# Optimization experiments

Hardware: AMD Instinct MI355X
Metric: run time of the kernel (lower is better)

Reference implementation:

```python
import math
import jax
import jax.numpy as jnp
from jax import lax

D_MODEL = 1024
BATCH = 8
SEQ = 2048
DEPTH = 4
DEC_BATCH = 128
DEC_SEQ = 4

N_MIXERS = 3
N_A = (DEPTH + 2) // 3
N_B = (DEPTH + 1) // 3
N_C = DEPTH // 3

D_FF = -(-8 * D_MODEL // (3 * 256)) * 256
NORM_EPS = 1e-6

HG_EXPAND = 128
HG_HEADS = D_MODEL // HG_EXPAND
HG_DK = HG_EXPAND
HG_DV = D_MODEL // HG_HEADS
HG_CHUNK = 64
HG_MIN_F = 1e-30

RW_HEAD = 64
RW_HEADS = D_MODEL // RW_HEAD
RW_DECAY_LORA = 64
RW_A_LORA = 64
RW_GATE_LORA = 128
RW_GN_EPS = 64e-5

MB_EXPAND = 2
MB_DI = MB_EXPAND * D_MODEL
MB_HEADDIM = 64
MB_HEADS = MB_DI // MB_HEADDIM
MB_GROUPS = 4
MB_DSTATE = 128
MB_CONV = 4
MB_CONV_DIM = MB_DI + 2 * MB_GROUPS * MB_DSTATE
MB_IN = 2 * MB_DI + 2 * MB_GROUPS * MB_DSTATE + MB_HEADS
MB_CHUNK = 128


F32 = jnp.float32


def _rmsnorm(x, g, eps=NORM_EPS):
    xf = x.astype(F32)
    y = xf * lax.rsqrt(jnp.mean(xf * xf, axis=-1, keepdims=True) + eps)
    return (y * g.astype(F32)).astype(x.dtype)


def _swiglu(h, w_gate, w_up, w_down):
    return (jax.nn.silu(h @ w_gate) * (h @ w_up)) @ w_down


def _to_chunks(a, c):
    b, t = a.shape[0], a.shape[1]
    return jnp.moveaxis(a.reshape((b, t // c, c) + a.shape[2:]), 1, 0)


def _from_chunks(a):
    a = jnp.moveaxis(a, 0, 1)
    return a.reshape((a.shape[0], a.shape[1] * a.shape[2]) + a.shape[3:])


def _masked_exp(tri, diff):
    return jnp.where(tri, jnp.exp(jnp.where(tri, diff, 0.0)), 0.0)


def _gla_chunk_scan(q, k, v, log_f, s0, c):
    tri = jnp.tril(jnp.ones((c, c), dtype=bool))[None, :, :, None, None]

    def step(s, inp):
        qc, kc, vc, lfc = inp
        g = jnp.cumsum(lfc, axis=1)
        o_inter = jnp.einsum('bihk,bhkv->bihv', qc * jnp.exp(g), s)
        decay = _masked_exp(tri, g[:, :, None] - g[:, None, :])
        att = jnp.einsum('bihk,bjhk,bijhk->bhij', qc, kc, decay)
        o_intra = jnp.einsum('bhij,bjhv->bihv', att, vc)
        g_last = g[:, -1]
        k_dec = kc * jnp.exp(g_last[:, None] - g)
        s_new = jnp.exp(g_last)[..., None] * s + jnp.einsum('bjhk,bjhv->bhkv', k_dec, vc)
        return s_new, o_inter + o_intra

    s, o = lax.scan(step, s0, (_to_chunks(q, c), _to_chunks(k, c), _to_chunks(v, c), _to_chunks(log_f, c)))
    return _from_chunks(o), s


def _hgrn2(h, s0, w_in, lb_logits, j, norm_g, w_out):
    b, t, _ = h.shape
    proj = (h @ w_in).astype(F32)
    q_r, f_r, i_r, g_r = jnp.split(proj, 4, axis=-1)
    sm = jax.nn.softmax(lb_logits.astype(F32), axis=0)
    lb = (jnp.cumsum(sm, axis=0) - sm[0])[j]
    f = lb + (1.0 - lb) * jax.nn.sigmoid(f_r)
    log_f = jnp.log(jnp.maximum(f, HG_MIN_F))
    k = (1.0 - lb) * jax.nn.sigmoid(-f_r)
    q = jax.nn.silu(q_r)
    hd = lambda a: a.reshape(b, t, HG_HEADS, -1)
    c = math.gcd(t, HG_CHUNK)
    o, s = _gla_chunk_scan(hd(q), hd(k), hd(i_r), hd(log_f), s0.astype(F32), c)
    o = _rmsnorm(o, norm_g) * jax.nn.silu(hd(g_r))
    y = o.reshape(b, t, D_MODEL).astype(h.dtype) @ w_out
    return y, s.astype(s0.dtype)


def _rwkv7(h, s0, shift0, mu, w_rkv, w0, w1, w2, a0, a1, a2, g1, g2, k_k, k_a, r_k,
           lnx_w, lnx_b, w_out):
    b, t, d = h.shape
    hf = h.astype(F32)
    prev = jnp.concatenate([shift0[:, None].astype(F32), hf[:, :-1]], axis=1)
    xx = prev - hf
    xs = hf[None] + xx[None] * mu[:, None, None, :].astype(F32)
    rkv = jnp.einsum('nbtd,nde->nbte', xs[:3], w_rkv)
    r, k, v = rkv[0], rkv[1], rkv[2]
    w_log = -jax.nn.softplus(-(w0 + jnp.tanh(xs[3] @ w1) @ w2)) - 0.5
    decay = jnp.exp(-jnp.exp(w_log))
    a = jax.nn.sigmoid(a0 + (xs[4] @ a1) @ a2)
    gate = jax.nn.sigmoid(xs[5] @ g1) @ g2
    hd = lambda z: z.reshape(b, t, RW_HEADS, RW_HEAD)
    kk = hd(k * k_k)
    kk = kk * lax.rsqrt(jnp.maximum(jnp.sum(kk * kk, axis=-1, keepdims=True), 1e-24))
    k = k * (1.0 + (a - 1.0) * k_a)
    r, k, v, decay, a = hd(r), hd(k), hd(v), hd(decay), hd(a)

    def step(s, inp):
        r_t, w_t, k_t, v_t, kk_t, a_t = inp
        sa = jnp.einsum('bhvk,bhk->bhv', s, -kk_t)
        s = (s * w_t[:, :, None, :] + sa[..., None] * (kk_t * a_t)[:, :, None, :]
             + v_t[..., None] * k_t[:, :, None, :])
        return s, jnp.einsum('bhvk,bhk->bhv', s, r_t)

    tm = lambda z: jnp.moveaxis(z, 1, 0)
    s, o = lax.scan(step, s0.astype(F32), (tm(r), tm(decay), tm(k), tm(v), tm(kk), tm(a)))
    o = jnp.moveaxis(o, 0, 1)
    mean = jnp.mean(o, axis=-1, keepdims=True)
    var = jnp.mean(jnp.square(o - mean), axis=-1, keepdims=True)
    o = ((o - mean) * lax.rsqrt(var + RW_GN_EPS)).reshape(b, t, d) * lnx_w + lnx_b
    bonus = jnp.sum(r * k * r_k, axis=-1, keepdims=True) * v
    o = (o + bonus.reshape(b, t, d)) * gate
    y = o.astype(h.dtype) @ w_out
    return y, s.astype(s0.dtype), hf[:, -1].astype(shift0.dtype)


def _ssd_chunk_scan(x, bm, cm, dt, da, s0, c):
    tri = jnp.tril(jnp.ones((c, c), dtype=bool))[None, :, :, None, None]

    def step(s, inp):
        xc, bc, cc, dtc, dac = inp
        cum = jnp.cumsum(dac, axis=1)
        seg = _masked_exp(tri, cum[:, :, None] - cum[:, None, :])
        cb = jnp.einsum('bign,bjgn->bijg', cc, bc)
        m = cb[..., None] * seg * dtc[:, None]
        y_intra = jnp.einsum('bijgh,bjghp->bighp', m, xc)
        y_inter = jnp.einsum('bign,bghpn->bighp', cc, s) * jnp.exp(cum)[..., None]
        last = cum[:, -1]
        wts = dtc * jnp.exp(last[:, None] - cum)
        s_new = jnp.exp(last)[..., None, None] * s + jnp.einsum('bjgn,bjgh,bjghp->bghpn', bc, wts, xc)
        return s_new, y_intra + y_inter

    s, y = lax.scan(step, s0, (_to_chunks(x, c), _to_chunks(bm, c), _to_chunks(cm, c),
                               _to_chunks(dt, c), _to_chunks(da, c)))
    return _from_chunks(y), s


def _mamba2(h, s0, conv0, w_in, conv_w, conv_b, dt_bias, a_log, d_skip, norm_g, w_out):
    b, t, _ = h.shape
    ng, hg, pd, ns = MB_GROUPS, MB_HEADS // MB_GROUPS, MB_HEADDIM, MB_DSTATE
    zxbcdt = (h @ w_in).astype(F32)
    z = zxbcdt[..., :MB_DI]
    xbc = zxbcdt[..., MB_DI:MB_DI + MB_CONV_DIM]
    dt_r = zxbcdt[..., MB_DI + MB_CONV_DIM:]
    xpad = jnp.concatenate([conv0.astype(F32), xbc], axis=1)
    conv = conv_b.astype(F32)
    for w in range(MB_CONV):
        conv = conv + xpad[:, w:w + t] * conv_w[w]
    xbc = jax.nn.silu(conv)
    xs = xbc[..., :MB_DI].reshape(b, t, ng, hg, pd)
    bm = xbc[..., MB_DI:MB_DI + ng * ns].reshape(b, t, ng, ns)
    cm = xbc[..., MB_DI + ng * ns:].reshape(b, t, ng, ns)
    dt = jax.nn.softplus(dt_r + dt_bias).reshape(b, t, ng, hg)
    da = dt * (-jnp.exp(a_log.astype(F32))).reshape(ng, hg)
    c = math.gcd(t, MB_CHUNK)
    y, s = _ssd_chunk_scan(xs, bm, cm, dt, da, s0.astype(F32).reshape(b, ng, hg, pd, ns), c)
    y = y + d_skip.reshape(ng, hg)[:, :, None] * xs
    y = y.reshape(b, t, MB_DI) * jax.nn.silu(z)
    yg = y.reshape(b, t, ng, -1)
    yg = yg * lax.rsqrt(jnp.mean(yg * yg, axis=-1, keepdims=True) + NORM_EPS)
    y = yg.reshape(b, t, MB_DI) * norm_g
    out = y.astype(h.dtype) @ w_out
    return (out, s.reshape(b, MB_HEADS, pd, ns).astype(s0.dtype),
            xpad[:, -(MB_CONV - 1):].astype(conv0.dtype))


def _trunk(x, st_hg, st_wkv, st_shift, st_ssm, st_conv, p):
    new_hg, new_wkv, new_shift, new_ssm, new_conv = [], [], [], [], []
    for i in range(DEPTH):
        j = i // N_MIXERS
        h = _rmsnorm(x, p['norm_mix'][i])
        if i % N_MIXERS == 0:
            out, s = _hgrn2(h, st_hg[j], p['hg_w_in'][j], p['hg_lb_logits'], j,
                            p['hg_norm'][j], p['hg_w_out'][j])
            new_hg.append(s)
        elif i % N_MIXERS == 1:
            out, s, sh = _rwkv7(h, st_wkv[j], st_shift[j], p['rw_mu'][j], p['rw_w_rkv'][j],
                                p['rw_w0'][j], p['rw_w1'][j], p['rw_w2'][j],
                                p['rw_a0'][j], p['rw_a1'][j], p['rw_a2'][j],
                                p['rw_g1'][j], p['rw_g2'][j], p['rw_k_k'][j], p['rw_k_a'][j],
                                p['rw_r_k'][j], p['rw_lnx_w'][j], p['rw_lnx_b'][j], p['rw_w_out'][j])
            new_wkv.append(s)
            new_shift.append(sh)
        else:
            out, s, cv = _mamba2(h, st_ssm[j], st_conv[j], p['mb_w_in'][j], p['mb_conv_w'][j],
                                 p['mb_conv_b'][j], p['mb_dt_bias'][j], p['mb_A_log'][j],
                                 p['mb_D'][j], p['mb_norm'][j], p['mb_w_out'][j])
            new_ssm.append(s)
            new_conv.append(cv)
        x = x + out
        x = x + _swiglu(_rmsnorm(x, p['norm_ffn'][i]), p['ffn_w_gate'][i], p['ffn_w_up'][i],
                        p['ffn_w_down'][i])
    y = _rmsnorm(x, p['norm_final'])
    return (y, jnp.stack(new_hg), jnp.stack(new_wkv), jnp.stack(new_shift),
            jnp.stack(new_ssm), jnp.stack(new_conv))


def setup_inputs(seed: int = 0) -> dict:
    key = jax.random.key(seed)
    ks = iter(jax.random.split(key, 64))
    nrm = lambda shape, scale: scale * jax.random.normal(next(ks), shape, F32)
    D = D_MODEL
    inp = {}
    inp['x_prompt'] = nrm((BATCH, SEQ, D), 1.0)
    inp['x_sample'] = nrm((DEC_BATCH, DEC_SEQ, D), 1.0)
    inp['state_hgrn'] = nrm((N_A, DEC_BATCH, HG_HEADS, HG_DK, HG_DV), 0.5)
# ... rest of the reference not shown
```

## Files before the change

### kernel.hip

```cpp
#include <hip/hip_runtime.h>
#include <hip/hip_cooperative_groups.h>
#include <cstdio>
namespace cg = cooperative_groups;

#define LAS __attribute__((address_space(3)))
typedef unsigned short bf16_t;
typedef short bf16x8 __attribute__((ext_vector_type(8)));
typedef float f32x4 __attribute__((ext_vector_type(4)));
typedef float f32x2 __attribute__((ext_vector_type(2)));
typedef unsigned u32x4 __attribute__((ext_vector_type(4)));
typedef unsigned u32x2 __attribute__((ext_vector_type(2)));

constexpr int NT = 16896, NP = 16384, D = 1024, DFF = 2816;
constexpr float NORM_EPS = 1e-6f;
constexpr size_t O_HGP = 17301504, O_HGS = 19398656, O_WKVP = 52953088, O_WKVS = 53477376, O_SHP = 61865984, O_SHS = 61874176,
                 O_SSMP = 62005248, O_SSMS = 64102400, O_CVP = 97656832, O_CVS = 97730560;
constexpr size_t MiB = 1048576;
constexpr size_t WS_WB = 1 * MiB;
constexpr size_t W_GU = 0, W_GU_SZ = (size_t)5632 * 1024, W_D = W_GU + 4 * W_GU_SZ, W_D_SZ = (size_t)1024 * 2816, W_HGIN = W_D + 4 * W_D_SZ, W_HGIN_SZ = (size_t)4096 * 1024,
                 W_HGOUT = W_HGIN + 2 * W_HGIN_SZ, W_HGOUT_SZ = (size_t)1024 * 1024, W_RWIN = W_HGOUT + 2 * W_HGOUT_SZ, W_RWL2 = W_RWIN + (size_t)3328 * 2048,
                 W_RWOUT = W_RWL2 + (size_t)3072 * 256, W_MBIN = W_RWOUT + (size_t)1024 * 1024, W_MBOUT = W_MBIN + (size_t)5376 * 1024, W_END = W_MBOUT + (size_t)1024 * 2048;
static_assert(W_END * 2 <= 117 * MiB, "weights");
constexpr size_t WS_B0 = 119 * MiB, WS_B1 = WS_B0 + 66 * MiB, WS_B2 = WS_B1 + 99 * MiB, WS_B3 = WS_B2 + 66 * MiB, WS_B4 = WS_B3 + 99 * MiB, WS_END = WS_B4 + 3 * MiB;
constexpr int LDS_BYTES = 147456;

struct Params { const float* in[41]; float* out; unsigned char* ws; };
typedef const Params __attribute__((address_space(4))) * KParams;
__device__ __forceinline__ const Params& getp() { KParams k = (KParams)__builtin_amdgcn_kernarg_segment_ptr(); asm volatile("" : "+s"(k)); return *(const Params*)k; }

__device__ __forceinline__ int tidx() { int t = threadIdx.x; asm volatile("" : "+v"(t)); return t; }
__device__ __forceinline__ unsigned cvt_pk_bf16(float lo, float hi) { unsigned r; asm volatile("v_cvt_pk_bf16_f32 %0, %1, %2" : "=v"(r) : "v"(lo), "v"(hi)); return r; }
__device__ __forceinline__ float bflo(unsigned w) { return __uint_as_float(w << 16); }
__device__ __forceinline__ float bfhi(unsigned w) { return __uint_as_float(w & 0xffff0000u); }
__device__ __forceinline__ float sigmoidf_(float x) { return 1.0f / (1.0f + __expf(-x)); }
__device__ __forceinline__ float siluf_(float x) { return x * sigmoidf_(x); }
__device__ __forceinline__ float softplusf_(float x) { return fmaxf(x, 0.f) + log1pf(__expf(-fabsf(x))); }
template <int CTRL> __device__ __forceinline__ float dppf(float x) { return __int_as_float(__builtin_amdgcn_update_dpp(0, __float_as_int(x), CTRL, 0xf, 0xf, true)); }
__device__ __forceinline__ float red4(float x) { x += dppf<0xB1>(x); x += dppf<0x4E>(x); return x; }
__device__ __forceinline__ float red8(float x) { x = red4(x); x += dppf<0x141>(x); return x; }
__device__ __forceinline__ float red16(float x) { x = red8(x); x += dppf<0x140>(x); return x; }
__device__ __forceinline__ float red64(float x) { x = red16(x); x += __shfl_xor(x, 16); x += __shfl_xor(x, 32); return x; }
__device__ __forceinline__ f32x4 ld4(const float* p) { return *(const f32x4*)p; }

namespace pg8 {
constexpr int BM = 256, BK = 64, HALF = 128, HTB = HALF * BK * 2, NXCD = 8, WGM = 8;
__device__ __forceinline__ int lds_byte(int r, int c) { const int st = (r >> 4) * 2 + (c >> 5), rr = r & 15, cc = c & 31, ob = rr * 64 + cc * 2; return st * 1024 + (ob ^ (((ob >> 9) & 1) << 5)); }
__device__ __forceinline__ void stage_rc(int b, int& R, int& C) { const int st = b / 1024, sb = b % 1024, swz = sb ^ (((sb >> 9) & 1) << 5); R = (st >> 1) * 16 + swz / 64; C = (st & 1) * 32 + (swz % 64) / 2; }
struct Unit { int pm, pn, k0, nt, split; };
struct Gemm { const bf16_t* A; const bf16_t* Bt; int K; };
struct Sched {
    int nM, nN, nwg, G, c, ntF, nTail, tailPm0, tbase;
    __device__ __forceinline__ void init(int nM_, int nN_, int G_, int c_, int K, int tailRows  ) {
        nM = nM_; nN = nN_; nwg = nM * nN; G = G_; c = c_; ntF = K / BK; tbase = tailRows * nN; nTail = tbase * (K / 256); tailPm0 = nM_;
    }
    __device__ __forceinline__ bool next(int i, Unit& u) const {
        long L = (long)i * G + c;
        if (L < nwg) {
            int wgid = (int)L; { const int q = nwg / NXCD, r = nwg % NXCD, xcd = wgid % NXCD, off = wgid / NXCD; wgid = (xcd < r ? xcd * (q + 1) : r * (q + 1) + (xcd - r) * q) + off; }
            const int nig = WGM * nN, gid = wgid / nig, fm = gid * WGM, gsz = (nM - fm) < WGM ? (nM - fm) : WGM;
            u.pm = fm + ((wgid % nig) % gsz); u.pn = (wgid % nig) / gsz; u.k0 = 0; u.nt = ntF; u.split = 0; return true;
        }
        L -= nwg;
        if (L >= nTail) return false;
        const int ub = (int)L % tbase, s = (int)L / tbase;
        u.pm = tailPm0 + ub / nN; u.pn = ub % nN; u.k0 = s * 256; u.nt = 4; u.split = 1; return true;
    }
};

template <class Epi>
__device__ __forceinline__ void gemm_phase(LAS unsigned char* lds, const Gemm g, const Sched& S, const Epi& E) {
    const int tid = tidx(), wid = __builtin_amdgcn_readfirstlane(tid >> 6), lane = tid & 63, wr = wid >> 2, wc = wid & 3, fr = lane & 15, fq = lane >> 4;
    const int K = g.K;
    unsigned voffA[2];
#pragma unroll
    for (int i = 0; i < 2; ++i) { int R, C; stage_rc(tid * 16 + i * 8192, R, C); voffA[i] = (unsigned)(R * K + C) * 2u; }
    const size_t kstep = (size_t)(BK * 2);
    const size_t hstep = (size_t)HALF * K * 2;
    const size_t tstep = 2 * hstep;
    const unsigned ldsw = (unsigned)wid * 1024u;
    const int aoff = lds_byte(wr * 64 + fr, fq * 8), boff = lds_byte(wc * 32 + fr, fq * 8);
#define PG8_SA(b, h) (((b) * 2 + (h)) * HTB)
#define PG8_SB(b, h) ((4 + (b) * 2 + (h)) * HTB)
#define PG8_STAGE(bufoff, gbase, voff) do { _Pragma("unroll") for (int _i = 0; _i < 2; ++_i) \
        __builtin_amdgcn_global_load_lds((const unsigned*)((const char*)(gbase) + (voff)[_i]), (LAS unsigned*)(lds + (bufoff) + ldsw + _i * 8192), 16, 0, 0); } while (0)
#define PG8_LDA(dst, b, h) do { _Pragma("unroll") for (int m = 0; m < 4; ++m) _Pragma("unroll") for (int k = 0; k < 2; ++k) dst[m][k] = *(const LAS bf16x8*)(lds + PG8_SA(b, h) + aoff + m * 2048 + k * 1024); } while (0)
#define PG8_LDB(dst, b, h) do { _Pragma("unroll") for (int n = 0; n < 2; ++n) _Pragma("unroll") for (int k = 0; k < 2; ++k) dst[n][k] = *(const LAS bf16x8*)(lds + PG8_SB(b, h) + boff + n * 2048 + k * 1024); } while (0)
#define PG8_MMA(ai, bj, At, Bt) do { __builtin_amdgcn_s_setprio(1); _Pragma("unroll") for (int m = 0; m < 4; ++m) _Pragma("unroll") for (int n = 0; n < 2; ++n) _Pragma("unroll") for (int k = 0; k < 2; ++k) \
        acc[ai][bj][m][n] = __builtin_amdgcn_mfma_f32_16x16x32_bf16(Bt[n][k], At[m][k], acc[ai][bj][m][n], 0, 0, 0); __builtin_amdgcn_s_setprio(0); } while (0)
#define PG8_WAIT_V(n) asm volatile("s_waitcnt vmcnt(" #n ")" ::: "memory")
#define PG8_WAIT_L(n) asm volatile("s_waitcnt lgkmcnt(" #n ")" ::: "memory")
#define PG8_BAR __builtin_amdgcn_s_barrier()
#define PG8_SCHED __builtin_amdgcn_sched_barrier(0)
    Unit cur, nxt; int ui = 0;
    if (!S.next(0, cur)) return;
    f32x4 acc[2][2][4][2];
#pragma unroll
    for (int a = 0; a < 2; ++a)
#pragma unroll
        for (int b = 0; b < 2; ++b)
#pragma unroll
            for (int m = 0; m < 4; ++m)
#pragma unroll
                for (int n = 0; n < 2; ++n) acc[a][b][m][n] = (f32x4){0.f, 0.f, 0.f, 0.f};
    bf16x8 At[4][2], B0[2][2], B1[2][2];
    const char* cA = (const char*)g.A + (size_t)cur.pm * tstep + (size_t)cur.k0 * 2; const char* cB = (const char*)g.Bt + (size_t)cur.pn * tstep + (size_t)cur.k0 * 2;
    int nt = cur.nt;
    PG8_STAGE(PG8_SB(0, 0), cB, voffA); PG8_STAGE(PG8_SA(0, 0), cA, voffA); PG8_STAGE(PG8_SB(0, 1), cB + hstep, voffA); PG8_STAGE(PG8_SA(0, 1), cA + hstep, voffA);
    if (wr == 1) PG8_BAR;
    PG8_WAIT_V(4); PG8_BAR;
    PG8_STAGE(PG8_SB(1, 0), cB + kstep, voffA); PG8_STAGE(PG8_SA(1, 0), cA + kstep, voffA); PG8_STAGE(PG8_SB(1, 1), cB + hstep + kstep, voffA);
    PG8_WAIT_V(6); PG8_BAR;
    for (;;) {
        const bool has_next = S.next(ui + 1, nxt);
        const char* nA = has_next ? (const char*)g.A + (size_t)nxt.pm * tstep + (size_t)nxt.k0 * 2 : cA; const char* nB = has_next ? (const char*)g.Bt + (size_t)nxt.pn * tstep + (size_t)nxt.k0 * 2 : cB;
        for (int t = 0; t < nt; t += 2) {
            const bool last = (t == nt - 2);
            const char* a1 = cA + (size_t)(t + 1) * kstep;
            const char* a2 = last ? nA : cA + (size_t)(t + 2) * kstep; const char* b2 = last ? nB : cB + (size_t)(t + 2) * kstep;
            const char* a3 = a2 + kstep; const char* b3 = b2 + kstep;
            PG8_LDB(B0, 0, 0); PG8_SCHED; PG8_LDA(At, 0, 0); PG8_STAGE(PG8_SA(1, 1), a1 + hstep, voffA);
            PG8_WAIT_L(8); PG8_BAR; PG8_WAIT_L(0); PG8_MMA(0, 0, At, B0); PG8_BAR; PG8_SCHED;
            PG8_LDB(B1, 0, 1); PG8_STAGE(PG8_SB(0, 0), b2, voffA);
            PG8_BAR; PG8_WAIT_L(0); PG8_MMA(0, 1, At, B1); PG8_BAR;
            PG8_LDA(At, 0, 1); PG8_STAGE(PG8_SA(0, 0), a2, voffA);
            PG8_BAR; PG8_WAIT_L(0); PG8_MMA(1, 0, At, B0); PG8_BAR; PG8_SCHED;
            PG8_STAGE(PG8_SB(0, 1), b2 + hstep, voffA);
            PG8_WAIT_V(6); PG8_BAR; PG8_MMA(1, 1, At, B1); PG8_BAR;
            PG8_LDB(B0, 1, 0); PG8_SCHED; PG8_LDA(At, 1, 0); PG8_STAGE(PG8_SA(0, 1), a2 + hstep, voffA);
            PG8_WAIT_L(8); PG8_BAR; PG8_WAIT_L(0); PG8_MMA(0, 0, At, B0); PG8_BAR; PG8_SCHED;
            PG8_LDB(B1, 1, 1); PG8_STAGE(PG8_SB(1, 0), b3, voffA);
            PG8_BAR; PG8_WAIT_L(0); PG8_MMA(0, 1, At, B1); PG8_BAR;
            PG8_LDA(At, 1, 1); PG8_STAGE(PG8_SA(1, 0), a3, voffA);
            PG8_BAR; PG8_WAIT_L(0); PG8_MMA(1, 0, At, B0); PG8_BAR; PG8_SCHED;
            PG8_STAGE(PG8_SB(1, 1), b3 + hstep, voffA);
            PG8_WAIT_V(6); PG8_BAR; PG8_MMA(1, 1, At, B1); PG8_BAR;
        }
        E(acc, cur, wr, wc, fr, fq);
        if (!has_next) break;
#pragma unroll
        for (int a = 0; a < 2; ++a)
#pragma unroll
            for (int b = 0; b < 2; ++b)
#pragma unroll
                for (int m = 0; m < 4; ++m)
#pragma unroll
                    for (int n = 0; n < 2; ++n) acc[a][b][m][n] = (f32x4){0.f, 0.f, 0.f, 0.f};
        cur = nxt; cA = nA; cB = nB; nt = cur.nt; ++ui;
    }
    PG8_WAIT_V(0);
    if (wr == 0) PG8_BAR;
    PG8_BAR;
#undef PG8_SA
#undef PG8_SB
#undef PG8_STAGE
#undef PG8_LDA
#undef PG8_LDB
#undef PG8_MMA
#undef PG8_WAIT_V
#undef PG8_WAIT_L
#undef PG8_BAR
#undef PG8_SCHED
}
}

enum { EP_HG_IN = 0, EP_RW_IN, EP_RW_L2, EP_MB_IN, EP_RES, EP_FFN };
struct EpiArgs { void* p0; void* p1; void* p2; void* p3; const float* c0; const float* c1; int j; };
template <int MODE> struct Epi {
    EpiArgs a;
    __device__ __forceinline__ void st_bf4(bf16_t* p, f32x4 v) const { u32x2 w; w.x = cvt_pk_bf16(v[0], v[1]); w.y = cvt_pk_bf16(v[2], v[3]); *(u32x2*)p = w; }
    __device__ __forceinline__ void emit(int row, int col, f32x4 v, const pg8::Unit& u) const {
        if constexpr (MODE == EP_HG_IN) {
            const int seg = u.pn >> 2, cs = col & 1023;
            if (seg == 0) { f32x4 o; for (int i = 0; i < 4; ++i) o[i] = siluf_(v[i]); st_bf4((bf16_t*)a.p0 + (size_t)row * 1024 + cs, o); }
            else if (seg == 1) {
                f32x4 o;
                if (a.j) { const f32x4 l0 = ld4(a.c0 + cs), l1 = ld4(a.c0 + 1024 + cs);
                    for (int i = 0; i < 4; ++i) { const float lb = 1.0f / (1.0f + __expf(l0[i] - l1[i])); o[i] = lb + (1.0f - lb) * sigmoidf_(v[i]); } }
                else { for (int i = 0; i < 4; ++i) o[i] = sigmoidf_(v[i]); }
                *(f32x4*)((float*)a.p1 + (size_t)row * 1024 + cs) = o; }
            else if (seg == 2) { st_bf4((bf16_t*)a.p2 + (size_t)row * 1024 + cs, v); }
            else { f32x4 o; for (int i = 0; i < 4; ++i) o[i] = siluf_(v[i]); st_bf4((bf16_t*)a.p3 + (size_t)row * 1024 + cs, o); }
        } else if constexpr (MODE == EP_RW_IN) {
            if (u.pn < 12) st_bf4((bf16_t*)a.p0 + (size_t)row * 3072 + col, v);
            else { const int cs = col - 3072; f32x4 o;
                if (cs < 64) { for (int i = 0; i < 4; ++i) o[i] = tanhf(v[i]); } else if (cs < 128) o = v; else { for (int i = 0; i < 4; ++i) o[i] = sigmoidf_(v[i]); }
                st_bf4((bf16_t*)a.p1 + (size_t)row * 256 + cs, o); }
        } else if constexpr (MODE == EP_RW_L2) {
            const int seg = u.pn >> 2, cs = col & 1023;
            if (seg == 0) { const f32x4 w0 = ld4(a.c0 + cs); f32x4 o;
                for (int i = 0; i < 4; ++i) { const float wl = -softplusf_(-(w0[i] + v[i])) - 0.5f; o[i] = __expf(-__expf(wl)); }
                *(f32x4*)((float*)a.p0 + (size_t)row * 1024 + cs) = o; }
            else if (seg == 1) { const f32x4 a0 = ld4(a.c1 + cs); f32x4 o; for (int i = 0; i < 4; ++i) o[i] = sigmoidf_(a0[i] + v[i]); st_bf4((bf16_t*)a.p1 + (size_t)row * 1024 + cs, o); }
            else st_bf4((bf16_t*)a.p2 + (size_t)row * 1024 + cs, v);
        } else if constexpr (MODE == EP_MB_IN) {
            if (u.pn < 8) { f32x4 o; for (int i = 0; i < 4; ++i) o[i] = siluf_(v[i]); st_bf4((bf16_t*)a.p0 + (size_t)row * 2048 + col, o); }
// ... 274 lines not shown
                    o0 = red16(o0); o1 = red16(o1);
                    if (c == 0) *(LAS f32x2*)(o_s + t * 32 + vr0) = (f32x2){o0, o1};
                }
            }
            __syncthreads();
#pragma unroll
            for (int r = 0; r < 2; ++r) { const int idx = tid + 512 * r, tok = idx >> 5, vl = idx & 31;
                if (tok < ntok) O[(size_t)(row0 + t0 + tok) * 1024 + h * 64 + half * 32 + vl] = o_s[tok * 32 + vl]; }
        }
        if (w < 4) { *(f32x4*)(So + (size_t)(half * 32 + vr0) * 64 + 4 * c) = S0r; *(f32x4*)(So + (size_t)(half * 32 + vr0 + 1) * 64 + 4 * c) = S1r; }
    }
}
__device__ __forceinline__ void rwkv_post(const Params& p) {
    const float* O = (const float*)(p.ws + WS_B0); const bf16_t* RKV = (const bf16_t*)(p.ws + WS_B1); const bf16_t* GATE = (const bf16_t*)(p.ws + WS_B3) + (size_t)NT * 1024;
    const float* RHO = (const float*)(p.ws + WS_B4); bf16_t* A2 = (bf16_t*)(p.ws + WS_B2);
    const int tid_ = tidx(), lane = tid_ & 63, gw = blockIdx.x * 8 + (tid_ >> 6), nw = gridDim.x * 8;
    for (int m = gw; m < NT; m += nw) {
        const size_t off = (size_t)m * 1024 + lane * 16;
        f32x4 o[4]; float s = 0.f;
#pragma unroll
        for (int i = 0; i < 4; ++i) { o[i] = ld4(O + off + 4 * i); s += o[i][0] + o[i][1] + o[i][2] + o[i][3]; }
        s = red4(s); const float mean = s * (1.0f / 64.0f); float q = 0.f;
#pragma unroll
        for (int i = 0; i < 4; ++i) { o[i] = o[i] - mean; q += o[i][0] * o[i][0] + o[i][1] * o[i][1] + o[i][2] * o[i][2] + o[i][3] * o[i][3]; }
        q = red4(q); const float rstd = rsqrtf(q * (1.0f / 64.0f) + 64e-5f);
        const float rho = RHO[(size_t)m * 16 + (lane >> 2)];
        const u32x4 v0 = *(const u32x4*)(RKV + (size_t)m * 3072 + 2048 + lane * 16), v1 = *(const u32x4*)(RKV + (size_t)m * 3072 + 2048 + lane * 16 + 8);
        const u32x4 g0 = *(const u32x4*)(GATE + off), g1 = *(const u32x4*)(GATE + off + 8);
        const float vf[16] = {bflo(v0.x), bfhi(v0.x), bflo(v0.y), bfhi(v0.y), bflo(v0.z), bfhi(v0.z), bflo(v0.w), bfhi(v0.w), bflo(v1.x), bfhi(v1.x), bflo(v1.y), bfhi(v1.y), bflo(v1.z), bfhi(v1.z), bflo(v1.w), bfhi(v1.w)};
        const float gf[16] = {bflo(g0.x), bfhi(g0.x), bflo(g0.y), bfhi(g0.y), bflo(g0.z), bfhi(g0.z), bflo(g0.w), bfhi(g0.w), bflo(g1.x), bfhi(g1.x), bflo(g1.y), bfhi(g1.y), bflo(g1.z), bfhi(g1.z), bflo(g1.w), bfhi(g1.w)};
        float r[16];
#pragma unroll
        for (int i = 0; i < 4; ++i) { const f32x4 lw = ld4(p.in[30] + lane * 16 + 4 * i), lb = ld4(p.in[31] + lane * 16 + 4 * i);
#pragma unroll
            for (int qq = 0; qq < 4; ++qq) r[4 * i + qq] = (o[i][qq] * rstd * lw[qq] + lb[qq] + rho * vf[4 * i + qq]) * gf[4 * i + qq]; }
        u32x4 w0, w1; w0.x = cvt_pk_bf16(r[0], r[1]); w0.y = cvt_pk_bf16(r[2], r[3]); w0.z = cvt_pk_bf16(r[4], r[5]); w0.w = cvt_pk_bf16(r[6], r[7]);
        w1.x = cvt_pk_bf16(r[8], r[9]); w1.y = cvt_pk_bf16(r[10], r[11]); w1.z = cvt_pk_bf16(r[12], r[13]); w1.w = cvt_pk_bf16(r[14], r[15]);
        *(u32x4*)(A2 + off) = w0; *(u32x4*)(A2 + off + 8) = w1;
    }
}

__device__ __forceinline__ void mamba_scan(const Params& p, LAS unsigned char* lds) {
    const bf16_t* XBC = (const bf16_t*)(p.ws + WS_B1); const float* DT = (const float*)(p.ws + WS_B4); bf16_t* Y = (bf16_t*)(p.ws + WS_B3);
    const int tid = tidx(), w = tid >> 6, l = tid & 63, G = gridDim.x;
    for (size_t i = (size_t)blockIdx.x * 512 + tid; i < (size_t)136 * 3 * 384; i += (size_t)G * 512) {
        const int c8 = (int)(i % 384), rr = (int)((i / 384) % 3), sq = (int)(i / (384 * 3));
        const size_t m = sq < 8 ? (size_t)sq * 2048 + 2045 + rr : (size_t)NP + (size_t)(sq - 8) * 4 + 1 + rr;
        float* dst = sq < 8 ? p.out + O_CVP + ((size_t)sq * 3 + rr) * 3072 + c8 * 8 : p.out + O_CVS + ((size_t)(sq - 8) * 3 + rr) * 3072 + c8 * 8;
        const u32x4 x = *(const u32x4*)(XBC + m * 3072 + c8 * 8);
        *(f32x4*)dst = (f32x4){bflo(x.x), bfhi(x.x), bflo(x.y), bfhi(x.y)}; *(f32x4*)(dst + 4) = (f32x4){bflo(x.z), bfhi(x.z), bflo(x.w), bfhi(x.w)};
    }
    LAS float* raw_s = (LAS float*)lds;
    LAS float* xd_s = raw_s + 19 * 320;
    LAS float* x_s = xd_s + 16 * 64;
    LAS float* B_s = x_s + 16 * 64;
    LAS float* C_s = B_s + 16 * 128;
    LAS float* dt_s = C_s + 16 * 128;
    LAS float* yp_s = dt_s + 32;
    const int pl = l >> 2, nlo = l & 3, p0 = 4 * pl, n0 = 16 * w + 4 * nlo;
    for (int task = blockIdx.x; task < 256 + 4096; task += G) {
        int b, hd, T, row0; const float* S0; float* So; const float* cv0;
        if (task < 256) { b = task >> 5; hd = task & 31; T = 2048; row0 = b * 2048; S0 = nullptr; cv0 = nullptr; So = p.out + O_SSMP + ((size_t)b * 32 + hd) * 8192; }
        else { const int u = task - 256; b = u >> 5; hd = u & 31; T = 4; row0 = NP + b * 4; S0 = p.in[5] + ((size_t)b * 32 + hd) * 8192; cv0 = p.in[6] + (size_t)b * 3 * 3072; So = p.out + O_SSMS + ((size_t)b * 32 + hd) * 8192; }
        const int grp = hd >> 3;
        const float Aneg = -__expf(p.in[37][hd]), Dsk = p.in[38][hd];
        int gch = 0; float cw0 = 0.f, cw1 = 0.f, cw2 = 0.f, cw3 = 0.f, cbias = 0.f;
        if (tid < 320) { gch = tid < 64 ? hd * 64 + tid : (tid < 192 ? 2048 + grp * 128 + (tid - 64) : 2560 + grp * 128 + (tid - 192));
            cw0 = p.in[34][gch]; cw1 = p.in[34][3072 + gch]; cw2 = p.in[34][2 * 3072 + gch]; cw3 = p.in[34][3 * 3072 + gch]; cbias = p.in[35][gch]; }
        f32x4 hs[4];
#pragma unroll
        for (int jj = 0; jj < 4; ++jj) hs[jj] = S0 ? ld4(S0 + (size_t)(p0 + jj) * 128 + n0) : (f32x4){0.f, 0.f, 0.f, 0.f};
        const int nb = (T + 15) >> 4;
        u32x4 pre[2]; float pdt = 0.f;
        auto loadb = [&](int bt) {
            const int t0 = bt * 16, ntok = min(16, T - t0);
#pragma unroll
            for (int r = 0; r < 2; ++r) { const int gi = tid + 512 * r; if (gi < 760) { const int rr = gi / 40, c8 = gi % 40, tt = t0 - 3 + rr, lc = c8 * 8;
                    const int gc = lc < 64 ? hd * 64 + lc : (lc < 192 ? 2048 + grp * 128 + (lc - 64) : 2560 + grp * 128 + (lc - 192));
                    if (tt >= 0 && tt < t0 + ntok) pre[r] = *(const u32x4*)(XBC + (size_t)(row0 + tt) * 3072 + gc); } }
            if (tid < ntok) pdt = DT[(size_t)(row0 + t0 + tid) * 32 + hd];
        };
        loadb(0);
        for (int bt = 0; bt < nb; ++bt) {
            const int t0 = bt * 16, ntok = min(16, T - t0);
            __syncthreads();
#pragma unroll
            for (int r = 0; r < 2; ++r) { const int gi = tid + 512 * r; if (gi < 760) { const int rr = gi / 40, c8 = gi % 40, tt = t0 - 3 + rr, lc = c8 * 8;
                    f32x4 a = (f32x4){0.f, 0.f, 0.f, 0.f}, c = a;
                    if (tt >= 0) { if (tt < t0 + ntok) { const u32x4 x = pre[r]; a = (f32x4){bflo(x.x), bfhi(x.x), bflo(x.y), bfhi(x.y)}; c = (f32x4){bflo(x.z), bfhi(x.z), bflo(x.w), bfhi(x.w)}; } }
                    else if (cv0) { const int gc = lc < 64 ? hd * 64 + lc : (lc < 192 ? 2048 + grp * 128 + (lc - 64) : 2560 + grp * 128 + (lc - 192));
                        a = ld4(cv0 + (size_t)(3 + tt) * 3072 + gc); c = ld4(cv0 + (size_t)(3 + tt) * 3072 + gc + 4); }
                    *(LAS f32x4*)(raw_s + rr * 320 + lc) = a; *(LAS f32x4*)(raw_s + rr * 320 + lc + 4) = c; } }
            if (tid < ntok) { dt_s[tid] = pdt; dt_s[16 + tid] = __expf(pdt * Aneg); }
            __syncthreads();
            if (bt + 1 < nb) loadb(bt + 1);
            if (tid < 320) {
                float r0 = raw_s[0 * 320 + tid], r1 = raw_s[1 * 320 + tid], r2 = raw_s[2 * 320 + tid];
                for (int t = 0; t < ntok; ++t) {
                    const float r3 = raw_s[(t + 3) * 320 + tid];
                    const float cv = cbias + r0 * cw0 + r1 * cw1 + r2 * cw2 + r3 * cw3;
                    const float val = siluf_(cv);
                    if (tid < 64) { x_s[t * 64 + tid] = val; xd_s[t * 64 + tid] = val * dt_s[t]; }
                    else if (tid < 192) B_s[t * 128 + tid - 64] = val; else C_s[t * 128 + tid - 192] = val;
                    r0 = r1; r1 = r2; r2 = r3;
                }
            }
            __syncthreads();
            for (int t = 0; t < ntok; ++t) {
                const f32x4 B4 = *(const LAS f32x4*)(B_s + t * 128 + n0), C4 = *(const LAS f32x4*)(C_s + t * 128 + n0), xd = *(const LAS f32x4*)(xd_s + t * 64 + p0);
                const float dA = dt_s[16 + t];
                f32x4 y;
#pragma unroll
                for (int jj = 0; jj < 4; ++jj) { hs[jj] = hs[jj] * dA + xd[jj] * B4; const f32x4 pr = hs[jj] * C4; y[jj] = red4((pr[0] + pr[1]) + (pr[2] + pr[3])); }
                if (nlo == 0) *(LAS f32x4*)(yp_s + (t * 8 + w) * 64 + p0) = y;
            }
            __syncthreads();
#pragma unroll
            for (int r = 0; r < 2; ++r) { const int idx = tid + 512 * r, tok = idx >> 6, pp = idx & 63;
                if (tok < ntok) { float s = Dsk * x_s[tok * 64 + pp];
#pragma unroll
                    for (int ww = 0; ww < 8; ++ww) s += yp_s[(tok * 8 + ww) * 64 + pp];
                    Y[(size_t)(row0 + t0 + tok) * 2048 + hd * 64 + pp] = (bf16_t)(cvt_pk_bf16(s, 0.f) & 0xffffu); } }
        }
#pragma unroll
        for (int jj = 0; jj < 4; ++jj) *(f32x4*)(So + (size_t)(p0 + jj) * 128 + n0) = hs[jj];
    }
}
__device__ __forceinline__ void mamba_post(const Params& p) {
    const bf16_t* Y = (const bf16_t*)(p.ws + WS_B3); const bf16_t* Z = (const bf16_t*)(p.ws + WS_B2); bf16_t* A2 = (bf16_t*)(p.ws + WS_B1);
    const int tid_ = tidx(), lane = tid_ & 63, gw = blockIdx.x * 8 + (tid_ >> 6), nw = gridDim.x * 8;
    for (int m = gw; m < NT; m += nw) {
        const size_t off = (size_t)m * 2048 + lane * 32;
        float v[32]; float ss = 0.f;
#pragma unroll
        for (int i = 0; i < 4; ++i) { const u32x4 y = *(const u32x4*)(Y + off + 8 * i), z = *(const u32x4*)(Z + off + 8 * i);
            v[8 * i + 0] = bflo(y.x) * bflo(z.x); v[8 * i + 1] = bfhi(y.x) * bfhi(z.x); v[8 * i + 2] = bflo(y.y) * bflo(z.y); v[8 * i + 3] = bfhi(y.y) * bfhi(z.y);
            v[8 * i + 4] = bflo(y.z) * bflo(z.z); v[8 * i + 5] = bfhi(y.z) * bfhi(z.z); v[8 * i + 6] = bflo(y.w) * bflo(z.w); v[8 * i + 7] = bfhi(y.w) * bfhi(z.w); }
#pragma unroll
        for (int i = 0; i < 32; ++i) ss += v[i] * v[i];
        ss = red16(ss);
        const float rstd = rsqrtf(ss * (1.0f / 512.0f) + NORM_EPS);
#pragma unroll
        for (int i = 0; i < 4; ++i) { const f32x4 g0 = ld4(p.in[39] + lane * 32 + 8 * i), g1 = ld4(p.in[39] + lane * 32 + 8 * i + 4); u32x4 o;
            o.x = cvt_pk_bf16(v[8 * i] * rstd * g0[0], v[8 * i + 1] * rstd * g0[1]); o.y = cvt_pk_bf16(v[8 * i + 2] * rstd * g0[2], v[8 * i + 3] * rstd * g0[3]);
            o.z = cvt_pk_bf16(v[8 * i + 4] * rstd * g1[0], v[8 * i + 5] * rstd * g1[1]); o.w = cvt_pk_bf16(v[8 * i + 6] * rstd * g1[2], v[8 * i + 7] * rstd * g1[3]);
            *(u32x4*)(A2 + off + 8 * i) = o; }
    }
}

__global__ void __launch_bounds__(512, 2) mega(Params p_unused) {
    extern __shared__ __attribute__((aligned(16))) unsigned char shm[];
    LAS unsigned char* lds = (LAS unsigned char*)shm;
    cg::grid_group grid = cg::this_grid();
#define SYNC() grid.sync()
#define WSP (getp().ws)
#define WBP ((bf16_t*)(getp().ws + WS_WB))
    convert_weights(getp(), (LAS float*)lds);
    { const Params& p = getp(); norm_phase(p, 0, p.in[7], true); }
    SYNC();
#pragma unroll 1
    for (int layer = 0; layer < 4; ++layer) {
        const int kind = layer % 3, j = layer / 3;
        const bf16_t* resA; const bf16_t* resB; int resK;
        if (kind == 0) {
            { const Params& p = getp(); unsigned char* B1 = p.ws + WS_B1;
              EpiArgs ea{B1, p.ws + WS_B2, B1 + (size_t)NT * 2048, B1 + (size_t)NT * 4096, p.in[14], nullptr, j};
              run_gemm<EP_HG_IN>(lds, (const bf16_t*)(p.ws + WS_B0), (const bf16_t*)(p.ws + WS_WB) + W_HGIN + j * W_HGIN_SZ, 1024, 16, false, ea); }
            SYNC();
            hgrn_scan(getp(), j, lds);
            SYNC();
            hgrn_post(getp(), j);
            resA = (const bf16_t*)(WSP + WS_B3 + 66 * MiB); resB = WBP + W_HGOUT + j * W_HGOUT_SZ; resK = 1024;
        } else if (kind == 1) {
            { const Params& p = getp();
              EpiArgs ea{p.ws + WS_B1, p.ws + WS_B3 + (size_t)NT * 4096, nullptr, nullptr, nullptr, nullptr, 0};
              run_gemm<EP_RW_IN>(lds, (const bf16_t*)(p.ws + WS_B0), (const bf16_t*)(p.ws + WS_WB) + W_RWIN, 2048, 13, false, ea); }
            SYNC();
            { const Params& p = getp(); unsigned char* B3 = p.ws + WS_B3;
              EpiArgs e2{p.ws + WS_B2, B3, B3 + (size_t)NT * 2048, nullptr, p.in[19], p.in[22], 0};
              run_gemm<EP_RW_L2>(lds, (const bf16_t*)(B3 + (size_t)NT * 4096), (const bf16_t*)(p.ws + WS_WB) + W_RWL2, 256, 12, false, e2); }
            SYNC();
            rwkv_scan(getp(), lds);
            SYNC();
            rwkv_post(getp());
            resA = (const bf16_t*)(WSP + WS_B2); resB = WBP + W_RWOUT; resK = 1024;
        } else {
            { const Params& p = getp();
              EpiArgs ea{p.ws + WS_B2, p.ws + WS_B1, p.ws + WS_B4, nullptr, p.in[36], nullptr, 0};
              run_gemm<EP_MB_IN>(lds, (const bf16_t*)(p.ws + WS_B0), (const bf16_t*)(p.ws + WS_WB) + W_MBIN, 1024, 21, false, ea); }
            SYNC();
            mamba_scan(getp(), lds);
            SYNC();
            mamba_post(getp());
            resA = (const bf16_t*)(WSP + WS_B1); resB = WBP + W_MBOUT; resK = 2048;
        }
        SYNC();
        { EpiArgs er{getp().out, nullptr, nullptr, nullptr, nullptr, nullptr, 0};
          run_gemm<EP_RES>(lds, resA, resB, resK, 4, true, er); }
        SYNC();
        { const Params& p = getp(); norm_phase(p, 0, p.in[8] + layer * 1024, false); }
        SYNC();
        { const Params& p = getp(); EpiArgs ea{p.ws + WS_B1, nullptr, nullptr, nullptr, nullptr, nullptr, 0};
          run_gemm<EP_FFN>(lds, (const bf16_t*)(p.ws + WS_B0), (const bf16_t*)(p.ws + WS_WB) + W_GU + layer * W_GU_SZ, 1024, 22, false, ea); }
        SYNC();
        { const Params& p = getp(); EpiArgs er{p.out, nullptr, nullptr, nullptr, nullptr, nullptr, 0};
          run_gemm<EP_RES>(lds, (const bf16_t*)(p.ws + WS_B1), (const bf16_t*)(p.ws + WS_WB) + W_D + layer * W_D_SZ, 2816, 4, true, er); }
        SYNC();
        { const Params& p = getp();
          if (layer < 3) norm_phase(p, ((layer + 1) % 3 == 1) ? 1 : 0, p.in[7] + (layer + 1) * 1024, false);
          else norm_phase(p, 2, p.in[9], false); }
        if (layer < 3) SYNC();
    }
}

extern "C" void kernel_launch(void* const* d_in, const int* in_sizes, int n_in, void* d_out, int out_size, void* d_ws, size_t ws_size, hipStream_t stream) {
    static int grid_blocks = 0;
    if (!grid_blocks) {
        int dev = 0, cus = 0, per_cu = 0;
        hipGetDevice(&dev);
        hipDeviceGetAttribute(&cus, hipDeviceAttributeMultiprocessorCount, dev);
        hipFuncSetAttribute((const void*)mega, hipFuncAttributeMaxDynamicSharedMemorySize, LDS_BYTES);
        hipOccupancyMaxActiveBlocksPerMultiprocessor(&per_cu, (const void*)mega, 512, LDS_BYTES);
        if (per_cu < 1) per_cu = 1;
        grid_blocks = cus * per_cu;
        if (ws_size < WS_END) fprintf(stderr, "kernel_launch: workspace too small: %zu < %zu\n", ws_size, (size_t)WS_END);
    }
    Params p{};
    for (int i = 0; i < 41; ++i) p.in[i] = (const float*)d_in[i];
    p.out = (float*)d_out; p.ws = (unsigned char*)d_ws;
    void* args[] = {&p};
    hipError_t e = hipLaunchCooperativeKernel((const void*)mega, dim3(grid_blocks), dim3(512), args, LDS_BYTES, stream);
    if (e != hipSuccess) fprintf(stderr, "cooperative launch failed: %s (grid %d)\n", hipGetErrorString(e), grid_blocks);
}
```

Before: 7.023 ms.

## Replace cooperative grid sync with hierarchical per-XCD atomic barrier

Swaps the cooperative-groups grid.sync used between phases for a custom two-level barrier. Workgroups first arrive on a per-XCD counter, then one leader per XCD arrives on a top-level counter, and generation words release the waiters. The aim is to cut cross-die atomic traffic and per-sync latency across the many phase barriers of the persistent megakernel. In exchange it adds a memset of the counter words on every launch, keeps its cached state in the last 16 bytes of LDS (which the phase code may also use), and includes spin timeouts that could silently break synchronisation.

```diff
diff --git a/kernel.hip b/kernel.hip
--- a/kernel.hip
+++ b/kernel.hip
@@ -41,6 +41,67 @@
 __device__ __forceinline__ float red16(float x) { x = red8(x); x += dppf<0x140>(x); return x; }
 __device__ __forceinline__ float red64(float x) { x = red16(x); x += __shfl_xor(x, 16); x += __shfl_xor(x, 32); return x; }
 __device__ __forceinline__ f32x4 ld4(const float* p) { return *(const f32x4*)p; }
+
+#define XB_TMO      128
+#define XB_XCNT(j)  (256  + 64 * (j))
+#define XB_XSUB(j)  (1280 + 64 * (j))
+#define XB_XGEN(j)  (2304 + 64 * (j))
+#define XB_TOP      3328
+#define XB_TOPGEN   3392
+#define XCD_BAR_WORDS 3456
+#define XB_SPIN_CAP (1u << 18)
+__device__ __forceinline__ unsigned xb_ld(unsigned* p)              { return __hip_atomic_load(p, __ATOMIC_RELAXED, __HIP_MEMORY_SCOPE_AGENT); }
+__device__ __forceinline__ unsigned xb_add(unsigned* p, unsigned v) { return __hip_atomic_fetch_add(p, v, __ATOMIC_RELAXED, __HIP_MEMORY_SCOPE_AGENT); }
+__device__ __forceinline__ unsigned xb_xcc_id() { return (unsigned)__builtin_amdgcn_s_getreg((3 << 11) | 20) & 0xFu; }
+#define XB_SPIN(cond, bar) do { unsigned _sp = 0; while (cond) { __builtin_amdgcn_s_sleep(1); \
+    if ((++_sp & 255u) == 0u) { if (xb_ld(&(bar)[XB_TMO])) break; if (_sp > XB_SPIN_CAP) { atomicAdd(&(bar)[XB_TMO], 1u); break; } } } } while (0)
+struct XcdBarrier { unsigned* bar; unsigned x; volatile LAS unsigned* st; };
+__device__ __forceinline__ XcdBarrier xcd_barrier_post(unsigned* bar, volatile LAS unsigned* st) {
+    XcdBarrier b; b.bar = bar; b.x = xb_xcc_id(); b.st = st;
+    if (threadIdx.x == 0) (void)xb_add(&bar[XB_XCNT(b.x)], 1u);
+    return b;
+}
+__device__ __forceinline__ void xcd_barrier_complete(unsigned* bar, unsigned x, unsigned& nloc, unsigned& nx) {
+    const unsigned G = gridDim.x * gridDim.y * gridDim.z;
+    unsigned sum, cnt, mine, sp = 0u;
+    for (;;) {
+        sum = 0u; cnt = 0u; mine = 0u;
+#pragma unroll
+        for (unsigned j = 0; j < 16; ++j) { const unsigned c = xb_ld(&bar[XB_XCNT(j)]); sum += c; cnt += (c > 0u) ? 1u : 0u; mine = (j == x) ? c : mine; }
+        if (sum == G) break;
+        __builtin_amdgcn_s_sleep(1);
+        if ((++sp & 255u) == 0u) { if (xb_ld(&bar[XB_TMO])) break; if (sp > XB_SPIN_CAP) { atomicAdd(&bar[XB_TMO], 1u); break; } }
+    }
+    nloc = mine > 0u ? mine : 1u; nx = cnt > 0u ? cnt : 1u;
+}
+__device__ __forceinline__ void xcd_barrier(const XcdBarrier& b) {
+    asm volatile("s_waitcnt vmcnt(0)" ::: "memory");
+    __syncthreads();
+    if (threadIdx.x == 0) {
+        unsigned* bar = b.bar;
+        __builtin_amdgcn_s_waitcnt(0);
+        unsigned nloc = b.st[0], nx = b.st[1];
+        if (nloc == 0u) { xcd_barrier_complete(bar, b.x, nloc, nx); b.st[0] = nloc; b.st[1] = nx; }
+        const unsigned old = xb_add(&bar[XB_XSUB(b.x)], 1u);
+        const unsigned gen = old / nloc;
+        if (old + 1u == (gen + 1u) * nloc) {
+            __builtin_amdgcn_fence(__ATOMIC_RELEASE, "agent");
+            asm volatile("s_waitcnt vmcnt(0)" ::: "memory");
+            const unsigned og = xb_add(&bar[XB_TOP], 1u);
+            const unsigned tg = og / nx;
+            if (og + 1u == (tg + 1u) * nx) xb_add(&bar[XB_TOPGEN], 1u);
+            else XB_SPIN(xb_ld(&bar[XB_TOPGEN]) == tg, bar);
+            __builtin_amdgcn_fence(__ATOMIC_ACQUIRE, "agent");
+            xb_add(&bar[XB_XGEN(b.x)], 1u);
+            asm volatile("s_waitcnt vmcnt(0)" ::: "memory");
+        } else {
+            XB_SPIN(xb_ld(&bar[XB_XGEN(b.x)]) == gen, bar);
+            __builtin_amdgcn_fence(__ATOMIC_ACQUIRE, "agent");
+            asm volatile("s_waitcnt vmcnt(0)" ::: "memory");
+        }
+    }
+    __syncthreads();
+}
 
 namespace pg8 {
 constexpr int BM = 256, BK = 64, HALF = 128, HTB = HALF * BK * 2, NXCD = 8, WGM = 8;
@@ -621,12 +682,16 @@
     extern __shared__ __attribute__((aligned(16))) unsigned char shm[];
     LAS unsigned char* lds = (LAS unsigned char*)shm;
     cg::grid_group grid = cg::this_grid();
-#define SYNC() grid.sync()
+    volatile LAS unsigned* xst = (volatile LAS unsigned*)(lds + LDS_BYTES - 16);
+    if (threadIdx.x < 4) xst[threadIdx.x] = 0u;
+    __syncthreads();
+    const XcdBarrier xbar = xcd_barrier_post((unsigned*)getp().ws, xst);
+#define SYNC() xcd_barrier(xbar)
 #define WSP (getp().ws)
 #define WBP ((bf16_t*)(getp().ws + WS_WB))
     convert_weights(getp(), (LAS float*)lds);
     { const Params& p = getp(); norm_phase(p, 0, p.in[7], true); }
-    SYNC();
+    grid.sync();
 #pragma unroll 1
     for (int layer = 0; layer < 4; ++layer) {
         const int kind = layer % 3, j = layer / 3;
@@ -694,6 +759,7 @@
         grid_blocks = cus * per_cu;
         if (ws_size < WS_END) fprintf(stderr, "kernel_launch: workspace too small: %zu < %zu\n", ws_size, (size_t)WS_END);
     }
+    (void)hipMemsetAsync(d_ws, 0, XCD_BAR_WORDS * 4, stream);
     Params p{};
     for (int i = 0; i < 41; ++i) p.in[i] = (const float*)d_in[i];
     p.out = (float*)d_out; p.ws = (unsigned char*)d_ws;
```

Result: faster. 6.336 ms (-9.8%).
